# Kernel tuning notes

Measured on AMD Instinct MI355X. Metric: run time of the kernel, lower is better.

The kernel has to match this reference:

```python
"""Hybrid decoder trunk: DEPTH layers of a Hymba-style parallel-head-group block.

Each layer (pre-RMSNorm everywhere, plain residual adds):
  x = x + 1/2 * SwiGLU_1(RMSNorm(x))                    # macaron half-step FFN
  x = x + W_out [ norm(attn_group) || norm(rglru_group) ]  # parallel head groups
  x = x + 1/2 * SwiGLU_2(RMSNorm(x))                    # macaron half-step FFN
followed by one final RMSNorm.

The mixing block reads one normalised input through ONE combined projection whose
columns are partitioned into q | k | v (dilated attention, 8 heads x 64) and
x-branch | gate-branch (RG-LRU, 8 channel blocks x 64).

Inputs : x (BATCH, SEQ, D_MODEL) float32 plus per-layer parameters stacked on a
         leading DEPTH axis.
Output : (BATCH, SEQ, D_MODEL).
"""
import math
import jax, jax.numpy as jnp
from jax import lax

D_MODEL = 1024
BATCH = 16
SEQ = 2048
DEPTH = 4

D_MIX = D_MODEL
D_ATTN = D_MIX // 2
D_REC = D_MIX - D_ATTN
HEAD_DIM = 64
N_ATTN_HEADS = D_ATTN // HEAD_DIM
N_REC_BLOCKS = 8
REC_BLOCK = D_REC // N_REC_BLOCKS
CONV_WIDTH = 4
LRU_C = 8.0
DILATED_PATTERNS = ((128, 1), (512, 4), (2048, 16))
ROPE_THETA = 10000.0
D_FF = 256 * ((8 * D_MODEL // 3 + 255) // 256)
D_IN_PROJ = 3 * D_ATTN + 2 * D_REC
EPS = 1e-6


def rms_norm(x, g):
    xf = x.astype(jnp.float32)
    var = jnp.mean(xf * xf, axis=-1, keepdims=True)
    return (xf * lax.rsqrt(var + EPS) * g.astype(jnp.float32)).astype(x.dtype)


def swiglu_ffn(x, g, w_in, w_out):
    h = rms_norm(x, g) @ w_in
    gate, up = jnp.split(h, 2, axis=-1)
    return (jax.nn.silu(gate) * up) @ w_out


def rope_tables(seq):
    pos = jnp.arange(seq, dtype=jnp.float32)
    inv = ROPE_THETA ** (-jnp.arange(0, HEAD_DIM, 2, dtype=jnp.float32) / HEAD_DIM)
    ang = pos[:, None] * inv[None, :]
    return jnp.cos(ang), jnp.sin(ang)


def apply_rope(t, cos, sin):
    tf = t.astype(jnp.float32)
    half = HEAD_DIM // 2
    t1, t2 = tf[..., :half], tf[..., half:]
    c = cos[None, :, None, :]
    s = sin[None, :, None, :]
    return jnp.concatenate([t1 * c - t2 * s, t2 * c + t1 * s], axis=-1)


def dilated_band_attention(q, k, v, window, dilation):
    """Causal dilated sliding window: query t attends to t - j*dilation, j = 0..window/dilation.

    Keys are gathered by stride (positions split into `dilation` residue classes), then a
    banded causal attention of width steps = window/dilation runs inside each class in
    blocks of `steps` queries against [previous block | current block] keys.
    Returns unnormalised numerator (B,S,H,Dh), row max (B,S,H,1), denominator (B,S,H,1).
    """
    B, S, H, Dh = q.shape
    steps = window // dilation
    L = S // dilation
    nb = -(-L // steps)
    Lp = nb * steps

    def to_classes(t):
        return t.reshape(B, L, dilation, H, Dh).transpose(0, 2, 3, 1, 4)

    qc, kc, vc = to_classes(q), to_classes(k), to_classes(v)
    qc = jnp.pad(qc, ((0, 0), (0, 0), (0, 0), (0, Lp - L), (0, 0)))
    kc = jnp.pad(kc, ((0, 0), (0, 0), (0, 0), (steps, Lp - L), (0, 0)))
    vc = jnp.pad(vc, ((0, 0), (0, 0), (0, 0), (steps, Lp - L), (0, 0)))

    def band_keys(t):
        prev = t[:, :, :, :Lp].reshape(B, dilation, H, nb, steps, Dh)
        cur = t[:, :, :, steps:].reshape(B, dilation, H, nb, steps, Dh)
        return jnp.concatenate([prev, cur], axis=-2)

    q_blk = qc.reshape(B, dilation, H, nb, steps, Dh)
    k_blk, v_blk = band_keys(kc), band_keys(vc)

    scores = jnp.einsum('bdhnqc,bdhnkc->bdhnqk', q_blk, k_blk,
                        preferred_element_type=jnp.float32) / math.sqrt(Dh)
    qi = jnp.arange(steps)[:, None]
    kj = jnp.arange(2 * steps)[None, :]
    dist = qi + steps - kj
    key_idx = jnp.arange(nb)[:, None, None] * steps - steps + kj[None]
    valid = (dist >= 0)[None] & (dist <= steps)[None] & (key_idx >= 0)
    scores = jnp.where(valid, scores, -jnp.inf)
    m = jnp.max(scores, axis=-1, keepdims=True)
    p = jnp.exp(scores - m)
    s = jnp.sum(p, axis=-1, keepdims=True)
    num = jnp.einsum('bdhnqk,bdhnkc->bdhnqc', p, v_blk.astype(jnp.float32))

    def from_classes(t):
        c = t.shape[-1]
        t = t.reshape(B, dilation, H, Lp, c)[:, :, :, :L]
        return t.transpose(0, 3, 1, 2, 4).reshape(B, S, H, c)

    return from_classes(num), from_classes(m), from_classes(s)


def dilated_attention_group(q, k, v):
    nums, ms, ss = [], [], []
    for window, dilation in DILATED_PATTERNS:
        n_, m_, s_ = dilated_band_attention(q, k, v, window, dilation)
        nums.append(n_); ms.append(m_); ss.append(s_)
    m_all = jnp.maximum(jnp.maximum(ms[0], ms[1]), ms[2])
    ws = [jnp.exp(m_ - m_all) for m_ in ms]
    numer = nums[0] * ws[0] + nums[1] * ws[1] + nums[2] * ws[2]
    denom = ss[0] * ws[0] + ss[1] * ws[1] + ss[2] * ws[2]
    return numer / denom


def causal_depthwise_conv(x, w, b):
    C = x.shape[-1]
    out = lax.conv_general_dilated(
        x, w[:, None, :].astype(x.dtype), window_strides=(1,),
        padding=[(CONV_WIDTH - 1, 0)], dimension_numbers=('NWC', 'WIO', 'NWC'),
        feature_group_count=C)
    return out + b


def block_diag_linear(x, w, b):
    B, S, _ = x.shape
    xb = x.reshape(B, S, N_REC_BLOCKS, REC_BLOCK)
    return jnp.einsum('bsgi,gij->bsgj', xb, w).reshape(B, S, D_REC) + b


def rglru_group(xb, gb, conv_w, conv_b, w_a, b_a, w_x, b_x, lam):
    xr = causal_depthwise_conv(xb, conv_w, conv_b).astype(jnp.float32)
    r = jax.nn.sigmoid(block_diag_linear(xr, w_a.astype(jnp.float32), b_a.astype(jnp.float32)))
    i = jax.nn.sigmoid(block_diag_linear(xr, w_x.astype(jnp.float32), b_x.astype(jnp.float32)))
    log_a = -LRU_C * r * jax.nn.softplus(-lam.astype(jnp.float32))
    a = jnp.exp(log_a)
    u = jnp.sqrt(-jnp.expm1(2.0 * log_a)) * (i * xr)

    def combine(c1, c2):
        a1, b1 = c1
        a2, b2 = c2
        return a1 * a2, a2 * b1 + b2

    _, h = lax.associative_scan(combine, (a, u), axis=1)
    return h * jax.nn.gelu(gb.astype(jnp.float32))


def hybrid_mixer(x, norm_g, w_in, conv_w, conv_b, w_a, b_a, w_x, b_x, lam,
                 attn_out_g, rec_out_g, w_out, cos, sin):
    B, S, _ = x.shape
    h = rms_norm(x, norm_g)
    proj = h @ w_in
    q, k, v, xb, gb = jnp.split(
        proj, [D_ATTN, 2 * D_ATTN, 3 * D_ATTN, 3 * D_ATTN + D_REC], axis=-1)
    q = apply_rope(q.reshape(B, S, N_ATTN_HEADS, HEAD_DIM), cos, sin)
    k = apply_rope(k.reshape(B, S, N_ATTN_HEADS, HEAD_DIM), cos, sin)
    v = v.reshape(B, S, N_ATTN_HEADS, HEAD_DIM).astype(jnp.float32)
    y_attn = dilated_attention_group(q, k, v).reshape(B, S, D_ATTN)
    y_rec = rglru_group(xb, gb, conv_w, conv_b, w_a, b_a, w_x, b_x, lam)
    merged = jnp.concatenate(
        [rms_norm(y_attn, attn_out_g), rms_norm(y_rec, rec_out_g)], axis=-1).astype(x.dtype)
    return merged @ w_out


def setup_inputs(seed: int = 0) -> dict:
    key = jax.random.key(seed)
    ks = jax.random.split(key, 20)
    L = DEPTH

    def nrm(k, shape, scale):
        return jax.random.normal(k, shape, jnp.float32) * scale

    def gain(k, shape):
        return 1.0 + 0.02 * jax.random.normal(k, shape, jnp.float32)

    a0 = jax.random.uniform(ks[12], (L, D_REC), jnp.float32, minval=0.9, maxval=0.999)
    return {
        "x": nrm(ks[0], (BATCH, SEQ, D_MODEL), 1.0),
        "ffn1_norm": gain(ks[1], (L, D_MODEL)),
        "ffn1_w_in": nrm(ks[2], (L, D_MODEL, 2 * D_FF), D_MODEL ** -0.5),
        "ffn1_w_out": nrm(ks[3], (L, D_FF, D_MODEL), D_FF ** -0.5),
        "mix_norm": gain(ks[4], (L, D_MODEL)),
        "w_in": nrm(ks[5], (L, D_MODEL, D_IN_PROJ), D_MODEL ** -0.5),
        "conv_w": nrm(ks[6], (L, CONV_WIDTH, D_REC), CONV_WIDTH ** -0.5),
        "conv_b": nrm(ks[7], (L, D_REC), 0.01),
        "rg_w_a": nrm(ks[8], (L, N_REC_BLOCKS, REC_BLOCK, REC_BLOCK), REC_BLOCK ** -0.5),
        "rg_b_a": nrm(ks[9], (L, D_REC), 0.01),
        "rg_w_x": nrm(ks[10], (L, N_REC_BLOCKS, REC_BLOCK, REC_BLOCK), REC_BLOCK ** -0.5),
        "rg_b_x": nrm(ks[11], (L, D_REC), 0.01),
        "rg_lambda": jnp.log(a0) - jnp.log1p(-a0),
        "attn_out_norm": gain(ks[13], (L, D_ATTN)),
        "rec_out_norm": gain(ks[14], (L, D_REC)),
        "w_out": nrm(ks[15], (L, D_MIX, D_MODEL), D_MIX ** -0.5),
        "ffn2_norm": gain(ks[16], (L, D_MODEL)),
        "ffn2_w_in": nrm(ks[17], (L, D_MODEL, 2 * D_FF), D_MODEL ** -0.5),
        "ffn2_w_out": nrm(ks[18], (L, D_FF, D_MODEL), D_FF ** -0.5),
        "final_norm": gain(ks[19], (D_MODEL,)),
    }


def reference(x, ffn1_norm, ffn1_w_in, ffn1_w_out, mix_norm, w_in, conv_w, conv_b,
              rg_w_a, rg_b_a, rg_w_x, rg_b_x, rg_lambda, attn_out_norm, rec_out_norm,
              w_out, ffn2_norm, ffn2_w_in, ffn2_w_out, final_norm):
    cos, sin = rope_tables(x.shape[1])
    for l in range(DEPTH):
        x = x + 0.5 * swiglu_ffn(x, ffn1_norm[l], ffn1_w_in[l], ffn1_w_out[l])
        x = x + hybrid_mixer(x, mix_norm[l], w_in[l], conv_w[l], conv_b[l],
                             rg_w_a[l], rg_b_a[l], rg_w_x[l], rg_b_x[l], rg_lambda[l],
                             attn_out_norm[l], rec_out_norm[l], w_out[l], cos, sin)
        x = x + 0.5 * swiglu_ffn(x, ffn2_norm[l], ffn2_w_in[l], ffn2_w_out[l])
    return rms_norm(x, final_norm)
```

## Files before the change

kernel.hip:

```cpp
#include <hip/hip_runtime.h>
#include <hip/hip_cooperative_groups.h>
#include <cstdio>
#include <cstdint>
#include <cmath>
namespace cg = cooperative_groups;
namespace pg8 {
#define PG8_LAS __attribute__((address_space(3)))
typedef unsigned short bf16_t;
typedef short bf16x8 __attribute__((ext_vector_type(8)));
typedef float f32x4 __attribute__((ext_vector_type(4)));
typedef unsigned u32x4 __attribute__((ext_vector_type(4)));
constexpr int BM = 256, BK = 64, HALF = 128, HTB = HALF * BK * 2  , STAGE_BYTES = 8 * HTB, NXCD = 8, WGM = 8;

__host__ __device__ __forceinline__ int lds_byte(int r, int c) { const int st = (r >> 4) * 2 + (c >> 5), rr = r & 15, cc = c & 31, ob = rr * 64 + cc * 2; return st * 1024 + (ob ^ (((ob >> 9) & 1) << 5)); }
__host__ __device__ __forceinline__ void stage_rc(int b, int& R, int& C) { const int st = b / 1024, sb = b % 1024, swz = sb ^ (((sb >> 9) & 1) << 5); R = (st >> 1) * 16 + swz / 64; C = (st & 1) * 32 + (swz % 64) / 2; }
__host__ __device__ __forceinline__ int perm32(int rho) { const int n = rho >> 4, i = rho & 15; return 8 * (i >> 2) + 4 * n + (i & 3); }

struct Unit { int pm, pn; };
struct Gemm { const bf16_t* A; const bf16_t* Bt; int M, N, K; };

struct StaticOrder {
    int nM, nN, nwg, G, c;
    __host__ __device__ void init(int M, int N, int G_, int c_) { nM = M / BM; nN = N / BM; nwg = nM * nN; G = G_; c = c_; }
    __host__ __device__ bool next(int i, Unit& u) const {
// ... 181 lines not shown
                    bf16_t* prow = P + (size_t)row * ldp + u.pn * BM;
#pragma unroll
                    for (int bj = 0; bj < 2; ++bj) {
                        const f32x4 v0 = acc[ai][bj][m][0] * r, v1 = acc[ai][bj][m][1] * r;
                        u32x4 w; w.x = cvt_pk_bf16(v0[0], v0[1]); w.y = cvt_pk_bf16(v0[2], v0[3]); w.z = cvt_pk_bf16(v1[0], v1[1]); w.w = cvt_pk_bf16(v1[2], v1[3]);
                        *(u32x4*)(prow + bj * HALF + wc * 32 + 8 * fq) = w;
                    }
                }
        }
    }
};

struct MixOrder : StaticOrder {
    const float* ssqa; const float* ssqr; PG8_LAS float* rsb;
    typedef const __attribute__((address_space(1))) f32x4* gp_t;
    struct Pre { f32x4 a0, a1, r0, r1, r2, r3; };
    __device__ __forceinline__ void issue(const Unit& u, Pre& p) const {
        int t = threadIdx.x; asm volatile("" : "+v"(t));
        if (t < 256) { const int row = u.pm * BM + t; gp_t pa = (gp_t)(ssqa + (size_t)row * 8), pr = (gp_t)(ssqr + (size_t)row * 16);
            p.a0 = pa[0]; p.a1 = pa[1]; p.r0 = pr[0]; p.r1 = pr[1]; p.r2 = pr[2]; p.r3 = pr[3]; }
    }
    __device__ __forceinline__ void commit(const Unit& u, int ui, const Pre& p) const {
        int t = threadIdx.x; asm volatile("" : "+v"(t));
        if (t < 256) {
            const float sa = ((p.a0[0] + p.a0[1]) + (p.a0[2] + p.a0[3])) + ((p.a1[0] + p.a1[1]) + (p.a1[2] + p.a1[3]));
            const float sr = (((p.r0[0] + p.r0[1]) + (p.r0[2] + p.r0[3])) + ((p.r1[0] + p.r1[1]) + (p.r1[2] + p.r1[3]))) + (((p.r2[0] + p.r2[1]) + (p.r2[2] + p.r2[3])) + ((p.r3[0] + p.r3[1]) + (p.r3[2] + p.r3[3])));
            const float ra = 1.0f / sqrtf(sa * (1.0f / 512.0f) + 1e-6f), rr = 1.0f / sqrtf(sr * (1.0f / 512.0f) + 1e-6f);
            rsb[(ui & 1) * 256 + t] = rr; rsb[512 + (ui & 1) * 256 + t] = ra / rr;
        }
    }
    __device__ __forceinline__ void a_ready(const Unit& u, int ui) const { Pre p; issue(u, p); commit(u, ui, p); }
};
struct EpiResidMix {
    static constexpr bool PERM = true, AFTER_DRAIN = false; static constexpr int MID_T = 8;
    const float* base; float* out; bf16_t* xb; float* ssq; int ldc; const PG8_LAS float* rsb;
    __device__ __forceinline__ void mid(f32x4 (&acc)[2][2][4][2], int ui, int wr, int fr) const {
#pragma unroll
        for (int ai = 0; ai < 2; ++ai)
#pragma unroll
            for (int m = 0; m < 4; ++m) { const float q = rsb[512 + (ui & 1) * 256 + ai * HALF + wr * 64 + m * 16 + fr];
#pragma unroll
// ... 131 lines not shown
        PG8_STAGE(PG8_SB(0, 0), cB, voffB); PG8_STAGE(PG8_SB(0, 1), cB + hstep, voffB); PG8_STAGE(PG8_SA(0, 0), cA, voffA); PG8_STAGE(PG8_SA(0, 1), cA + hstep, voffA);
        if (wr == 1) PG8_BAR;
        PG8_WAIT_V(2); PG8_BAR;
        PG8_STAGE(PG8_SB(1, 0), cB + kstep, voffB); PG8_STAGE(PG8_SA(1, 0), cA + kstep, voffA); PG8_STAGE(PG8_SB(1, 1), cB + hstep + kstep, voffB);
        PG8_WAIT_V(6); PG8_BAR;
    } else {
        PG8_STAGE(PG8_SB(0, 0), cB, voffB); PG8_STAGE(PG8_SA(0, 0), cA, voffA); PG8_STAGE(PG8_SB(0, 1), cB + hstep, voffB); PG8_STAGE(PG8_SA(0, 1), cA + hstep, voffA);
        if (wr == 1) PG8_BAR;
        PG8_WAIT_V(4); PG8_BAR;
        PG8_STAGE(PG8_SB(1, 0), cB + kstep, voffB); PG8_STAGE(PG8_SA(1, 0), cA + kstep, voffA); PG8_STAGE(PG8_SB(1, 1), cB + hstep + kstep, voffB);
        PG8_WAIT_V(6); PG8_BAR;
    }
    for (;;) {
        const bool has_next = S.next(ui + 1, nxt);
        const char* nA = has_next ? (const char*)g.A + (size_t)nxt.pm * tstep : cA; const char* nB = has_next ? (const char*)g.Bt + (size_t)nxt.pn * tstep : cB;
        for (int t = 0; t < nt; t += 2) {
            const bool last = (t == nt - 2);
            const char* a1 = cA + (size_t)(t + 1) * kstep;
            const char* a2 = last ? nA : cA + (size_t)(t + 2) * kstep; const char* b2 = last ? nB : cB + (size_t)(t + 2) * kstep;
            const char* a3 = a2 + kstep; const char* b3 = b2 + kstep;
            if (last && has_next) S.a_ready_inloop(nxt, ui + 1);
            if constexpr (Epi::MID_T >= 0) { if (t == Epi::MID_T) E.mid(acc, ui, wr, fr); }
            if constexpr (SP2) {
            PG8_LDB(B0, 0, 0); PG8_LDB(B1, 0, 1); PG8_SCHED; PG8_LDA(At, 0, 0); PG8_STAGE(PG8_SA(1, 1), a1 + hstep, voffA);
            PG8_WAIT_V(8); PG8_WAIT_L(0); PG8_BAR; PG8_MMA(0, 0, At, B0); PG8_MMA(0, 1, At, B1); PG8_BAR; PG8_SCHED;
            PG8_LDA(At, 0, 1); PG8_STAGE(PG8_SB(0, 0), b2, voffB); PG8_STAGE(PG8_SB(0, 1), b2 + hstep, voffB); PG8_STAGE(PG8_SA(0, 0), a2, voffA);
            PG8_WAIT_V(8); PG8_WAIT_L(0); PG8_BAR; PG8_MMA(1, 0, At, B0); PG8_MMA(1, 1, At, B1); PG8_BAR; PG8_SCHED;
            PG8_LDB(B0, 1, 0); PG8_LDB(B1, 1, 1); PG8_SCHED; PG8_LDA(At, 1, 0); PG8_STAGE(PG8_SA(0, 1), a2 + hstep, voffA);
            PG8_WAIT_V(8); PG8_WAIT_L(0); PG8_BAR; PG8_MMA(0, 0, At, B0); PG8_MMA(0, 1, At, B1); PG8_BAR; PG8_SCHED;
            PG8_LDA(At, 1, 1); PG8_STAGE(PG8_SB(1, 0), b3, voffB); PG8_STAGE(PG8_SB(1, 1), b3 + hstep, voffB); PG8_STAGE(PG8_SA(1, 0), a3, voffA);
            PG8_WAIT_V(8); PG8_WAIT_L(0); PG8_BAR; PG8_MMA(1, 0, At, B0); PG8_MMA(1, 1, At, B1); PG8_BAR; PG8_SCHED;
            } else {
            PG8_LDB(B0, 0, 0); PG8_SCHED; PG8_LDA(At, 0, 0); PG8_STAGE(PG8_SA(1, 1), a1 + hstep, voffA);
            PG8_WAIT_L(8); PG8_BAR; PG8_WAIT_L(0); PG8_MMA(0, 0, At, B0); PG8_BAR; PG8_SCHED;
            PG8_LDB(B1, 0, 1); PG8_STAGE(PG8_SB(0, 0), b2, voffB);
            PG8_BAR; PG8_WAIT_L(0); PG8_MMA(0, 1, At, B1); PG8_BAR;
            PG8_LDA(At, 0, 1); PG8_STAGE(PG8_SA(0, 0), a2, voffA);
            PG8_BAR; PG8_WAIT_L(0); PG8_MMA(1, 0, At, B0); PG8_BAR; PG8_SCHED;
            PG8_STAGE(PG8_SB(0, 1), b2 + hstep, voffB);
            PG8_WAIT_V(6); PG8_BAR; PG8_MMA(1, 1, At, B1); PG8_BAR;
            PG8_LDB(B0, 1, 0); PG8_SCHED; PG8_LDA(At, 1, 0); PG8_STAGE(PG8_SA(0, 1), a2 + hstep, voffA);
            PG8_WAIT_L(8); PG8_BAR; PG8_WAIT_L(0); PG8_MMA(0, 0, At, B0); PG8_BAR; PG8_SCHED;
            PG8_LDB(B1, 1, 1); PG8_STAGE(PG8_SB(1, 0), b3, voffB);
            PG8_BAR; PG8_WAIT_L(0); PG8_MMA(0, 1, At, B1); PG8_BAR;
            PG8_LDA(At, 1, 1); PG8_STAGE(PG8_SA(1, 0), a3, voffA);
            PG8_BAR; PG8_WAIT_L(0); PG8_MMA(1, 0, At, B0); PG8_BAR; PG8_SCHED;
            PG8_STAGE(PG8_SB(1, 1), b3 + hstep, voffB);
            PG8_WAIT_V(6); PG8_BAR; PG8_MMA(1, 1, At, B1); PG8_BAR;
            }
        }
        if constexpr (ALIGN_EPI) { if (wr == 0) PG8_BAR; }
        if constexpr (!Epi::AFTER_DRAIN) { typename Sched::Pre pre; if (has_next) S.issue(nxt, pre); E(acc, cur, ui, wr, wc, fr, fq); if (has_next) S.commit(nxt, ui + 1, pre); S.done(cur); }
        if (!has_next) break;
#pragma unroll
        for (int a = 0; a < 2; ++a)
#pragma unroll
            for (int b = 0; b < 2; ++b)
#pragma unroll
                for (int m = 0; m < 4; ++m)
#pragma unroll
                    for (int n = 0; n < 2; ++n) acc[a][b][m][n] = (f32x4){0.f, 0.f, 0.f, 0.f};
        cur = nxt; cA = nA; cB = nB; ++ui;
        if constexpr (ALIGN_EPI) { if (wr == 1) PG8_BAR; }
    }
    PG8_WAIT_V(0);
// ... 8 lines not shown
#undef PG8_MMA
#undef PG8_WAIT_V
#undef PG8_WAIT_L
#undef PG8_BAR
#undef PG8_SCHED
}
}
#include <hip/hip_bf16.h>
#include <cmath>
namespace attn_body {
using bf16=__hip_bfloat16;
using bf16x8=__attribute__((ext_vector_type(8)))short;
using s16x4=__attribute__((ext_vector_type(4)))short;
using f32x16=__attribute__((ext_vector_type(16)))float;
using u32x4=__attribute__((ext_vector_type(4)))unsigned;
constexpr int BATCH=16,NHEAD=8,SEQ=2048,D=64,DM=2560,OPITCH=1024;
constexpr int NW=8,QBLK=32,QB=QBLK*NW,KVBLK=64,NQB=SEQ/QB;
constexpr int ATTN_PITCH=DM, ATTN_UNIT_ROWS=QB;
__device__ __forceinline__ int crow(int r,int hi){return (r&3)+8*(r>>2)+4*hi;}
#define SBAR() __builtin_amdgcn_sched_barrier(0)
__device__ __forceinline__ void cmask(f32x16&p0,f32x16&p1,int jb,int qrel,int hi){
  const float NEG=-INFINITY; int kb=64*jb+4*hi;
  #pragma unroll
  for(int r=0;r<16;++r){int kv=kb+(r&3)+8*(r>>2); if(kv>qrel)p0[r]=NEG; if(kv+32>qrel)p1[r]=NEG;}
}

constexpr int NSLOT=3, SLOTB=8192;
constexpr int TAB_TOP=2047, TAB_N=2320, TAB_COPYB=TAB_N*4, LDS_TAB=86016, LDS_TAB_END=LDS_TAB+4*TAB_COPYB;
constexpr int LDS_K=0, LDS_V=NSLOT*SLOTB, LDS_WS=2*NSLOT*SLOTB, LDS_OST=LDS_WS+NW*64*4, LDS_BYTES=LDS_OST+NW*4096;
constexpr float C2=0.125f*1.4426950408889634f;
__device__ __forceinline__ void glds16(const void*gsrc,unsigned lds_dst){unsigned keep;
// ... 173 lines not shown
  float rli[16];
  #pragma unroll
  for(int r=0;r<16;++r)rli[r]=__builtin_amdgcn_rcpf(wsf[32+crow(r,hi)]);
  bf16*Ow=O+(rowbase+q0+wid*QBLK)*OPITCH+h*D;
  { bf16*stg=(bf16*)(shm+LDS_OST)+wid*2048;
    #pragma unroll
    for(int r=0;r<16;++r){const int orow=crow(r,hi);
      #pragma unroll
      for(int d0=0;d0<2;++d0)stg[orow*64+d0*32+r32]=__float2bfloat16(o[d0][r]*rli[r]);}
    asm volatile("s_waitcnt lgkmcnt(0)":::"memory");
    #pragma unroll
    for(int i=0;i<4;++i){const int row=i*8+(lane>>3),ch=lane&7; const u32x4 v=*(const u32x4*)(stg+row*64+ch*8); ATTN_STORE16(Ow+(long)row*OPITCH+ch*8,v);
      float sq=0.f;
      #pragma unroll
      for(int e=0;e<4;++e){const float lo=__uint_as_float(v[e]<<16),hi2=__uint_as_float(v[e]&0xffff0000u); sq+=lo*lo+hi2*hi2;}
      sq+=__shfl_xor(sq,1); sq+=__shfl_xor(sq,2); sq+=__shfl_xor(sq,4);
      if(ch==0) SSQA[(rowbase+q0+wid*QBLK+row)*NHEAD+h]=sq; } }
  asm volatile("s_waitcnt lgkmcnt(0)\n\ts_barrier":::"memory");
  #undef DMA_K
  #undef DMA_V
  #undef BIAS
  #undef START
  #undef RESC
  #undef ROT
}
constexpr int ATTN_LDS_BYTES=LDS_TAB_END;
__device__ __forceinline__ void build_bias_table(char*shm){
  float*tab=(float*)(shm+LDS_TAB);
  int tid_l=threadIdx.x; asm volatile("":"+v"(tid_l));
  for(int idx=tid_l;idx<4*TAB_N;idx+=512){ const int a=idx/TAB_N,j=idx-a*TAB_N,d=TAB_TOP-(j+a);
    const int w=(d<=128?1:0)+(((d&3)==0&&d<=512)?1:0)+(((d&15)==0)?1:0);
// ... 13 lines not shown
  AttnUnit u;
  for(int i=0;S.next(i,u);++i){ S.a_ready(u); attn_unit<THRL>(u.bh/NHEAD,u.bh%NHEAD,u.qb,T.Q,T.K,T.V,T.O,T.SSQA,lds); S.done(u); }
}
#undef SBAR
#undef WAIT_BAR
}

#define GAS __attribute__((address_space(1)))
#define LAS __attribute__((address_space(3)))
typedef unsigned short bf16;
typedef unsigned v4u __attribute__((ext_vector_type(4)));
typedef float f32x4 __attribute__((ext_vector_type(4)));

constexpr int BATCH = 16, SEQ = 2048, DM = 1024, DEPTH = 4, M = BATCH * SEQ;
constexpr int DFF = 2816, NFF = 2 * DFF, DATT = 512, DREC = 512, NPROJ = 2560, NH = 8, HD = 64;
constexpr int NWAVES = 8, NTHR = 512;
constexpr float EPS = 1e-6f;
constexpr int LDS_BYTES = 147456;
constexpr int NCHUNK = 16, CHUNK = SEQ / NCHUNK;

constexpr size_t MiB = 1u << 20;
constexpr size_t WS_CTL = 0;
constexpr size_t WS_ROPE = 1 * MiB;
constexpr size_t WS_CARRY = 2 * MiB;
constexpr size_t WS_W = 4 * MiB;
constexpr size_t W_F1I = 0, W_F1O = W_F1I + (size_t)NFF * DM * 2, W_IN = W_F1O + (size_t)DM * DFF * 2, W_OUT = W_IN + (size_t)NPROJ * DM * 2,
                 W_F2I = W_OUT + (size_t)DM * DM * 2, W_F2O = W_F2I + (size_t)NFF * DM * 2, W_END = W_F2O + (size_t)DM * DFF * 2;
static_assert(W_END == 40 * MiB, "weights");
constexpr size_t WS_XB = WS_W + 4 * 40 * MiB;
constexpr size_t WS_HP = WS_XB + 64 * MiB;
constexpr size_t WS_MG = WS_HP + 176 * MiB;
constexpr size_t WS_A = WS_MG + 64 * MiB;
constexpr size_t WS_SSQ = WS_A + 4 * MiB;
constexpr size_t WS_END = WS_SSQ + 2 * MiB;
static_assert(WS_END <= 512 * MiB, "ws");

struct Args { const float* in[20]; float* out; unsigned char* ws; };

__device__ __forceinline__ unsigned f2bf(float f) { unsigned u = __builtin_bit_cast(unsigned, f); return (u + 0x7fffu + ((u >> 16) & 1u)) >> 16; }
__device__ __forceinline__ unsigned pk2(float lo, float hi) { return f2bf(lo) | (f2bf(hi) << 16); }
__device__ __forceinline__ float bflo(unsigned u) { return __uint_as_float(u << 16); }
__device__ __forceinline__ float bfhi(unsigned u) { return __uint_as_float(u & 0xffff0000u); }
__device__ __forceinline__ float wave_sum(float v) {
#pragma unroll
    for (int o = 1; o < 64; o <<= 1) v += __shfl_xor(v, o);
    return v;
}
__device__ __forceinline__ float sigmoid_f(float x) { return 1.0f / (1.0f + __expf(-x)); }
__device__ __forceinline__ float fsigmoid(float x) { return __builtin_amdgcn_rcpf(1.0f + __builtin_amdgcn_exp2f(-1.4426950408889634f * x)); }
__device__ __forceinline__ float fgelu_tanh(float x) { const float y = 0.7978845608028654f * (x + 0.044715f * x * x * x); const float t = 1.0f - 2.0f * __builtin_amdgcn_rcpf(__builtin_amdgcn_exp2f(2.8853900817779268f * y) + 1.0f); return 0.5f * x * (1.0f + t); }
__device__ __forceinline__ float gelu_tanh_f(float x) { const float y = 0.7978845608028654f * (x + 0.044715f * x * x * x); const float t = 1.0f - 2.0f / (__expf(2.0f * y) + 1.0f); return 0.5f * x * (1.0f + t); }

__device__ __forceinline__ int dst_row(int n, int mode) {
    if (mode == 1) { const int half = n >= DFF ? 1 : 0, nn = n - half * DFF; return (nn / 128) * 256 + half * 128 + (nn % 128); }
    if (mode == 2 && n < 1024) { const int d = n & 63, hn = d >> 5, dl = d & 31; return (n & ~63) + 32 * (dl >> 4) + 8 * ((dl >> 2) & 3) + 4 * hn + (dl & 3); }
    return n;
}
__device__ __forceinline__ void transpose_item(const float* W, int K, int N, bf16* WT, int mode, const float* gain, LAS float* scr, int item, int lane) {
    const int nblk = N / 32, kb = item / nblk, nb = item % nblk, k0 = 64 * kb, n0 = 32 * nb;
    { f32x4 wv[8];
// ... 114 lines not shown
        for (int kk = 0; kk < 2; ++kk) { const float* wsrc = ((nb >> 1) ? wx : wa) + ((size_t)g * 64 + 32 * kk + 8 * fq) * 64 + hf * 32 + 16 * (nb & 1) + fr;
            unsigned pk[4];
#pragma unroll
            for (int e = 0; e < 4; ++e) pk[e] = pk2(wsrc[(2 * e) * 64], wsrc[(2 * e + 1) * 64]);
            wb[nb][kk] = __builtin_bit_cast(rg_bf16x8, (v4u){pk[0], pk[1], pk[2], pk[3]}); }
    float gba[2], gbx[2], gsp[2];
#pragma unroll
    for (int cb = 0; cb < 2; ++cb) { const int cj = g * 64 + hf * 32 + 16 * cb + fr; gba[cb] = ba[cj]; gbx[cb] = bxp[cj]; const float lamj = lam[cj];
        gsp[cb] = -8.0f * 1.4426950408889634f * ((lamj > 0.f) ? __logf(1.0f + __expf(-lamj)) : (-lamj + __logf(1.0f + __expf(lamj)))); }
    const int ctt = tid >> 2, ch0 = (tid & 3) * 16;
    const size_t rowb = (size_t)b * SEQ;
    const bf16* xsrc = PBp + 1536 + g * 64 + ch0;
    const bf16* gsrc = PBp + 2048 + g * 64 + hf * 32 + (tid & 3) * 8;
    v4u xv[4][2]; v4u gv;
#define RG_PREFETCH(t0) do { _Pragma("unroll") for (int k = 0; k < 4; ++k) { const int tg = (t0) + ctt - 3 + k; \
        if (tg >= 0) { const bf16* p = xsrc + (rowb + tg) * NPROJ; xv[k][0] = *(const v4u*)p; xv[k][1] = *(const v4u*)(p + 8); } else { xv[k][0] = (v4u){0u, 0u, 0u, 0u}; xv[k][1] = (v4u){0u, 0u, 0u, 0u}; } } \
        gv = *(const v4u*)(gsrc + (rowb + (t0) + ctt) * NPROJ); } while (0)
    RG_PREFETCH(0);
    __syncthreads();
    const int sc = tid & 31, ss = tid >> 5;
#pragma unroll 1
    for (int ck = 0; ck < 16; ++ck) {
        const int t0 = ck * 128;
        {
            unsigned pkx[8];
#pragma unroll
            for (int q4 = 0; q4 < 4; ++q4) {
                f32x4 o = *(const LAS f32x4*)(CW + 4 * 64 + ch0 + q4 * 4);
#pragma unroll
                for (int k = 0; k < 4; ++k) { const f32x4 wv = *(const LAS f32x4*)(CW + k * 64 + ch0 + q4 * 4);
#pragma unroll
                    for (int e = 0; e < 4; ++e) { const int ch = q4 * 4 + e; const unsigned w = ((ch >> 3) ? xv[k][1] : xv[k][0])[(ch & 7) >> 1]; const float x = (ch & 1) ? bfhi(w) : bflo(w); o[e] = fmaf(wv[e], x, o[e]); } }
// ... 45 lines not shown
            const float yf = __uint_as_float(yb << 16); YSQ[(ss * 8 + k) * 33 + sc] = yf * yf; }
        __syncthreads();
        if (ss == 15) HIN[sc] = h;
        if (tid < 128) { float sq = 0.f;
#pragma unroll
            for (int c2 = 0; c2 < 32; ++c2) sq += YSQ[tid * 33 + c2];
            SSQRp[(rowb + t0 + tid) * 16 + g * 2 + hf] = sq; }
    }
    __syncthreads();
#undef RG_PREFETCH
}

typedef const __attribute__((address_space(4))) Args* KARGS_T;
#define PH_BEGIN int tid_ = threadIdx.x; asm volatile("" : "+v"(tid_)); int ll = l; asm volatile("" : "+s"(ll)); \
    KARGS_T ap = (KARGS_T)__builtin_amdgcn_kernarg_segment_ptr(); asm volatile("" : "+s"(ap)); unsigned char* ws = ap->ws; \
    const int tid = tid_, lane = tid & 63, wave = __builtin_amdgcn_readfirstlane(tid >> 6), gw = bx * NWAVES + wave, gt = bx * NTHR + tid; (void)lane; (void)gw; (void)gt; (void)ll;

#define x_in (ap->in[0])
#define X (ap->out)
#define XB ((bf16*)(ws + WS_XB))
#define HB ((bf16*)(ws + WS_HP))
#define PB ((bf16*)(ws + WS_HP))
#define MG ((bf16*)(ws + WS_MG))
#define SSQ ((float*)(ws + WS_SSQ))
#define SSQA ((float*)(ws + WS_A))
#define SSQR ((float*)(ws + WS_A + 2 * MiB))
#define ROPE_C ((float*)(ws + WS_ROPE))
#define ROPE_S (ROPE_C + SEQ * 32)
#define CARRY_P ((float*)(ws + WS_CARRY))
#define CARRY_E (CARRY_P + BATCH * NCHUNK * DREC)
#define Wf1i ((bf16*)(ws + WS_W + (size_t)ll * W_END + W_F1I))
// ... 17 lines not shown
#define rg_lam LP(12, DREC)
#define attn_g LP(13, DATT)
#define rec_g LP(14, DREC)
#define w_out LP(15, DM * DM)
#define f2_norm LP(16, DM)
#define f2_wi LP(17, DM * NFF)
#define f2_wo LP(18, DFF * DM)
#define Xsrc ((ll == 0) ? x_in : (const float*)X)
__global__ void __launch_bounds__(NTHR, 2) hymba_fwd(Args args) {
    extern __shared__ __attribute__((aligned(16))) unsigned char lds_raw[];
    LAS unsigned char* lds = (LAS unsigned char*)lds_raw;
    constexpr int G = 256; const int bx = blockIdx.x; __builtin_assume(bx >= 0 && bx < 256); constexpr int NGW = G * NWAVES, NGT = G * NTHR;
    volatile LAS unsigned* MISC = (volatile LAS unsigned*)(lds + 131072 + 320);
    if (threadIdx.x < 32) MISC[threadIdx.x] = 0u;
    __syncthreads();
    { KARGS_T ap0 = (KARGS_T)__builtin_amdgcn_kernarg_segment_ptr(); (void)xcd_barrier_post((unsigned*)(ap0->ws + WS_CTL) + 4096, MISC + 8); }
#define GSYNC() do { KARGS_T apb = (KARGS_T)__builtin_amdgcn_kernarg_segment_ptr(); asm volatile("" : "+s"(apb)); XcdBarrier b_; b_.bar = (unsigned*)(apb->ws + WS_CTL) + 4096; b_.x = xb_xcc_id(); b_.st = (volatile LAS unsigned*)(lds + 131072 + 320) + 8; xcd_barrier(b_); } while (0)
    { const int l = 0; PH_BEGIN
    for (int i = gt; i < SEQ * 32; i += NGT) { const int pos = i >> 5, d = i & 31; const float inv = powf(10000.0f, -(float)(2 * d) / 64.0f); const float ang = (float)pos * inv;
        ROPE_C[i] = cosf(ang); ROPE_S[i] = sinf(ang); }
      for (int m = gw; m < M; m += NGW) {
          const f32x4* xr = (const f32x4*)(x_in + (size_t)m * DM) + lane; f32x4 v[4]; float sq = 0.f;
#pragma unroll
          for (int j = 0; j < 4; ++j) { v[j] = xr[64 * j]; sq += (v[j].x * v[j].x + v[j].y * v[j].y) + (v[j].z * v[j].z + v[j].w * v[j].w); }
          sq = wave_sum(sq);
          unsigned long long* o8 = (unsigned long long*)(XB + (size_t)m * DM) + lane;
#pragma unroll
          for (int j = 0; j < 4; ++j) o8[64 * j] = (unsigned long long)pk2(v[j].x, v[j].y) | ((unsigned long long)pk2(v[j].z, v[j].w) << 32);
          if (lane < 16) SSQ[(size_t)m * 16 + lane] = (lane == 0) ? sq : 0.f;
      } }
    for (int l = 0; l < DEPTH; ++l) {
        { PH_BEGIN
            LAS float* scr = (LAS float*)(lds + wave * 16384);
            constexpr int I_FI = (DM / 64) * (NFF / 32), I_FO = (DFF / 64) * (DM / 32), I_IN = (DM / 64) * (NPROJ / 32), I_OUT = (DM / 64) * (DM / 32);
            constexpr int NIT = 2 * (I_FI + I_FO) + I_IN + I_OUT;
            for (int it = gw; it < NIT; it += NGW) {
                int r = it;
                if (r < I_FI) { transpose_item(f1_wi, DM, NFF, Wf1i, 1, f1_norm, scr, r, lane); continue; } r -= I_FI;
                if (r < I_FO) { transpose_item(f1_wo, DFF, DM, Wf1o, 0, nullptr, scr, r, lane); continue; } r -= I_FO;
                if (r < I_IN) { transpose_item(w_in, DM, NPROJ, Win, 2, mix_norm, scr, r, lane); continue; } r -= I_IN;
                if (r < I_OUT) { const int k0_ = 64 * (r / (DM / 32)); transpose_item(w_out, DM, DM, Wout, 0, (k0_ < 512) ? attn_g : (rec_g - 512), scr, r, lane); continue; } r -= I_OUT;
                if (r < I_FI) { transpose_item(f2_wi, DM, NFF, Wf2i, 1, f2_norm, scr, r, lane); continue; } r -= I_FI;
                transpose_item(f2_wo, DFF, DM, Wf2o, 0, nullptr, scr, r, lane);
            }
        }
    }
    cg::this_grid().sync();

    for (int l = 0; l < DEPTH; ++l) {
        { PH_BEGIN pg8::Gemm g{XB, Wf1i, M, NFF, DM}; pg8::RsOrder S; S.init(M, NFF, G, bx); S.ssq = SSQ; S.rsb = (LAS float*)(lds + 131072 + 1024); pg8::EpiSwiGLU E{HB, DFF, S.rsb};
          pg8::gemm_phase<pg8::EpiSwiGLU, pg8::RsOrder, true, true>(lds, g, S, E); }
        GSYNC();
        { PH_BEGIN pg8::Gemm g{HB, Wf1o, M, DM, DFF}; pg8::StaticOrder S; S.init(M, DM, G, bx); pg8::EpiResid2B E{XB, SSQ, DM, 0.5f};
          pg8::gemm_phase<pg8::EpiResid2B, pg8::StaticOrder, true, true>(lds, g, S, E); }
        GSYNC();
        { PH_BEGIN pg8::Gemm g{XB, Win, M, NPROJ, DM}; pg8::RsOrder S; S.init(M, NPROJ, G, bx); S.ssq = SSQ; S.rsb = (LAS float*)(lds + 131072 + 1024); pg8::EpiProj E{PB, NPROJ, S.rsb, ROPE_C, ROPE_S};
          pg8::gemm_phase<pg8::EpiProj, pg8::RsOrder, true, true>(lds, g, S, E); }
        GSYNC();
        { PH_BEGIN
          { const int vcu = (G % 8 == 0) ? (bx % 8) * (G / 8) + bx / 8 : bx;
            for (int un = vcu; un < BATCH * 16; un += G) rglru_unit(lds, un, PB, MG, SSQR, conv_w, conv_b, rg_wa, rg_ba, rg_wx, rg_bx, rg_lam); }
          attn_body::build_bias_table((char*)lds_raw);
          const attn_body::AttnTensors AT{(const attn_body::bf16*)PB, (const attn_body::bf16*)(PB + 512), (const attn_body::bf16*)(PB + 1024), (attn_body::bf16*)MG, SSQA};
          const attn_body::StaticOrder S((int)G, (int)bx);
          attn_body::attn_phase<attn_body::StaticOrder>((char*)lds_raw, AT, S); }
        GSYNC();
        { PH_BEGIN pg8::Gemm g{MG, Wout, M, DM, DM}; pg8::MixOrder S; S.init(M, DM, G, bx); S.ssqa = SSQA; S.ssqr = SSQR; S.rsb = (LAS float*)(lds + 131072 + 1024);
          pg8::EpiResidMixB E{XB, SSQ, DM, S.rsb};
          pg8::gemm_phase<pg8::EpiResidMixB, pg8::MixOrder, true, true>(lds, g, S, E); }
        GSYNC();
        { PH_BEGIN pg8::Gemm g{XB, Wf2i, M, NFF, DM}; pg8::RsOrder S; S.init(M, NFF, G, bx); S.ssq = SSQ; S.rsb = (LAS float*)(lds + 131072 + 1024); pg8::EpiSwiGLU E{HB, DFF, S.rsb};
          pg8::gemm_phase<pg8::EpiSwiGLU, pg8::RsOrder, true, true>(lds, g, S, E); }
        GSYNC();
        { PH_BEGIN pg8::Gemm g{HB, Wf2o, M, DM, DFF}; pg8::StaticOrder S; S.init(M, DM, G, bx); pg8::EpiResid2B E{XB, SSQ, DM, 0.5f};
          pg8::gemm_phase<pg8::EpiResid2B, pg8::StaticOrder, true, true>(lds, g, S, E); }
        GSYNC();
    }
    { const int l = 0; PH_BEGIN
        const float* fg = ap->in[19];
        for (int m = gw; m < M; m += NGW) {
            const v4u w0 = *(const v4u*)(XB + (size_t)m * DM + lane * 16), w1 = *(const v4u*)(XB + (size_t)m * DM + lane * 16 + 8);
            const unsigned ww[8] = {w0.x, w0.y, w0.z, w0.w, w1.x, w1.y, w1.z, w1.w};
            float v[16]; float sq = 0.f;
#pragma unroll
            for (int i = 0; i < 8; ++i) { v[2 * i] = bflo(ww[i]); v[2 * i + 1] = bfhi(ww[i]); sq += v[2 * i] * v[2 * i] + v[2 * i + 1] * v[2 * i + 1]; }
            const float r = 1.0f / sqrtf(wave_sum(sq) * (1.0f / DM) + EPS);
            f32x4* op = (f32x4*)(X + (size_t)m * DM + lane * 16); const f32x4* gp = (const f32x4*)(fg + lane * 16);
#pragma unroll
            for (int i = 0; i < 4; ++i) { const f32x4 g4 = gp[i]; op[i] = (f32x4){v[4 * i] * r * g4[0], v[4 * i + 1] * r * g4[1], v[4 * i + 2] * r * g4[2], v[4 * i + 3] * r * g4[3]}; }
        }
    }
}

extern "C" void kernel_launch(void* const* d_in, const int* in_sizes, int n_in, void* d_out, int out_size, void* d_ws, size_t ws_size, hipStream_t stream) {
    static int grid = 0;
// ... 20 lines not shown
```

Baseline: 5.974 ms.

## Add XCD-local grid barrier, remap block ids by XCC, pad projection pitch

```diff
diff --git a/kernel.hip b/kernel.hip
--- a/kernel.hip
+++ b/kernel.hip
@@ -219,17 +219,18 @@
 struct MixOrder : StaticOrder {
     const float* ssqa; const float* ssqr; PG8_LAS float* rsb;
     typedef const __attribute__((address_space(1))) f32x4* gp_t;
-    struct Pre { f32x4 a0, a1, r0, r1, r2, r3; };
+    struct Pre { f32x4 a0, a1, r0, r1; };
     __device__ __forceinline__ void issue(const Unit& u, Pre& p) const {
         int t = threadIdx.x; asm volatile("" : "+v"(t));
         if (t < 256) { const int row = u.pm * BM + t; gp_t pa = (gp_t)(ssqa + (size_t)row * 8), pr = (gp_t)(ssqr + (size_t)row * 16);
-            p.a0 = pa[0]; p.a1 = pa[1]; p.r0 = pr[0]; p.r1 = pr[1]; p.r2 = pr[2]; p.r3 = pr[3]; }
+            p.a0 = pa[0]; p.a1 = pa[1]; p.r0 = pr[0]; p.r1 = pr[1]; }
     }
     __device__ __forceinline__ void commit(const Unit& u, int ui, const Pre& p) const {
         int t = threadIdx.x; asm volatile("" : "+v"(t));
         if (t < 256) {
+            gp_t pr = (gp_t)(ssqr + (size_t)(u.pm * BM + t) * 16); const f32x4 r2 = pr[2], r3 = pr[3];
             const float sa = ((p.a0[0] + p.a0[1]) + (p.a0[2] + p.a0[3])) + ((p.a1[0] + p.a1[1]) + (p.a1[2] + p.a1[3]));
-            const float sr = (((p.r0[0] + p.r0[1]) + (p.r0[2] + p.r0[3])) + ((p.r1[0] + p.r1[1]) + (p.r1[2] + p.r1[3]))) + (((p.r2[0] + p.r2[1]) + (p.r2[2] + p.r2[3])) + ((p.r3[0] + p.r3[1]) + (p.r3[2] + p.r3[3])));
+            const float sr = (((p.r0[0] + p.r0[1]) + (p.r0[2] + p.r0[3])) + ((p.r1[0] + p.r1[1]) + (p.r1[2] + p.r1[3]))) + (((r2[0] + r2[1]) + (r2[2] + r2[3])) + ((r3[0] + r3[1]) + (r3[2] + r3[3])));
             const float ra = 1.0f / sqrtf(sa * (1.0f / 512.0f) + 1e-6f), rr = 1.0f / sqrtf(sr * (1.0f / 512.0f) + 1e-6f);
             rsb[(ui & 1) * 256 + t] = rr; rsb[512 + (ui & 1) * 256 + t] = ra / rr;
         }
@@ -391,13 +392,17 @@
     for (;;) {
         const bool has_next = S.next(ui + 1, nxt);
         const char* nA = has_next ? (const char*)g.A + (size_t)nxt.pm * tstep : cA; const char* nB = has_next ? (const char*)g.Bt + (size_t)nxt.pn * tstep : cB;
-        for (int t = 0; t < nt; t += 2) {
+        constexpr int NSEG = (Epi::MID_T >= 0) ? 2 : 1;
+#pragma unroll 1
+        for (int seg = 0; seg < NSEG; ++seg) {
+        const int t_lo = (seg == 0) ? 0 : Epi::MID_T, t_hi = (NSEG == 2 && seg == 0) ? Epi::MID_T : nt;
+        if constexpr (Epi::MID_T >= 0) { if (seg == 1) E.mid(acc, ui, wr, fr); }
+        for (int t = t_lo; t < t_hi; t += 2) {
             const bool last = (t == nt - 2);
             const char* a1 = cA + (size_t)(t + 1) * kstep;
             const char* a2 = last ? nA : cA + (size_t)(t + 2) * kstep; const char* b2 = last ? nB : cB + (size_t)(t + 2) * kstep;
             const char* a3 = a2 + kstep; const char* b3 = b2 + kstep;
             if (last && has_next) S.a_ready_inloop(nxt, ui + 1);
-            if constexpr (Epi::MID_T >= 0) { if (t == Epi::MID_T) E.mid(acc, ui, wr, fr); }
             if constexpr (SP2) {
             PG8_LDB(B0, 0, 0); PG8_LDB(B1, 0, 1); PG8_SCHED; PG8_LDA(At, 0, 0); PG8_STAGE(PG8_SA(1, 1), a1 + hstep, voffA);
             PG8_WAIT_V(8); PG8_WAIT_L(0); PG8_BAR; PG8_MMA(0, 0, At, B0); PG8_MMA(0, 1, At, B1); PG8_BAR; PG8_SCHED;
@@ -426,6 +431,7 @@
             PG8_WAIT_V(6); PG8_BAR; PG8_MMA(1, 1, At, B1); PG8_BAR;
             }
         }
+        }
         if constexpr (ALIGN_EPI) { if (wr == 0) PG8_BAR; }
         if constexpr (!Epi::AFTER_DRAIN) { typename Sched::Pre pre; if (has_next) S.issue(nxt, pre); E(acc, cur, ui, wr, wc, fr, fq); if (has_next) S.commit(nxt, ui + 1, pre); S.done(cur); }
         if (!has_next) break;
@@ -464,7 +470,7 @@
 using s16x4=__attribute__((ext_vector_type(4)))short;
 using f32x16=__attribute__((ext_vector_type(16)))float;
 using u32x4=__attribute__((ext_vector_type(4)))unsigned;
-constexpr int BATCH=16,NHEAD=8,SEQ=2048,D=64,DM=2560,OPITCH=1024;
+constexpr int BATCH=16,NHEAD=8,SEQ=2048,D=64,DM=2816,OPITCH=1024;
 constexpr int NW=8,QBLK=32,QB=QBLK*NW,KVBLK=64,NQB=SEQ/QB;
 constexpr int ATTN_PITCH=DM, ATTN_UNIT_ROWS=QB;
 __device__ __forceinline__ int crow(int r,int hi){return (r&3)+8*(r>>2)+4*hi;}
@@ -668,7 +674,7 @@
       float sq=0.f;
       #pragma unroll
       for(int e=0;e<4;++e){const float lo=__uint_as_float(v[e]<<16),hi2=__uint_as_float(v[e]&0xffff0000u); sq+=lo*lo+hi2*hi2;}
-      sq+=__shfl_xor(sq,1); sq+=__shfl_xor(sq,2); sq+=__shfl_xor(sq,4);
+      sq+=__uint_as_float((unsigned)__builtin_amdgcn_ds_swizzle((int)__float_as_uint(sq),0x041F)); sq+=__uint_as_float((unsigned)__builtin_amdgcn_ds_swizzle((int)__float_as_uint(sq),0x081F)); sq+=__uint_as_float((unsigned)__builtin_amdgcn_ds_swizzle((int)__float_as_uint(sq),0x101F));
       if(ch==0) SSQA[(rowbase+q0+wid*QBLK+row)*NHEAD+h]=sq; } }
   asm volatile("s_waitcnt lgkmcnt(0)\n\ts_barrier":::"memory");
   #undef DMA_K
@@ -712,6 +718,7 @@
 
 constexpr int BATCH = 16, SEQ = 2048, DM = 1024, DEPTH = 4, M = BATCH * SEQ;
 constexpr int DFF = 2816, NFF = 2 * DFF, DATT = 512, DREC = 512, NPROJ = 2560, NH = 8, HD = 64;
+constexpr int PPITCH = 2816;
 constexpr int NWAVES = 8, NTHR = 512;
 constexpr float EPS = 1e-6f;
 constexpr int LDS_BYTES = 147456;
@@ -740,8 +747,10 @@
 __device__ __forceinline__ float bflo(unsigned u) { return __uint_as_float(u << 16); }
 __device__ __forceinline__ float bfhi(unsigned u) { return __uint_as_float(u & 0xffff0000u); }
 __device__ __forceinline__ float wave_sum(float v) {
-#pragma unroll
-    for (int o = 1; o < 64; o <<= 1) v += __shfl_xor(v, o);
+    v += __uint_as_float((unsigned)__builtin_amdgcn_ds_swizzle((int)__float_as_uint(v), 0x041F)); v += __uint_as_float((unsigned)__builtin_amdgcn_ds_swizzle((int)__float_as_uint(v), 0x081F));
+    v += __uint_as_float((unsigned)__builtin_amdgcn_ds_swizzle((int)__float_as_uint(v), 0x101F)); v += __uint_as_float((unsigned)__builtin_amdgcn_ds_swizzle((int)__float_as_uint(v), 0x201F));
+    v += __uint_as_float((unsigned)__builtin_amdgcn_ds_swizzle((int)__float_as_uint(v), 0x401F));
+    { auto rr = __builtin_amdgcn_permlane32_swap(__float_as_uint(v), __float_as_uint(v), false, false); v = __uint_as_float(rr[0]) + __uint_as_float(rr[1]); }
     return v;
 }
 __device__ __forceinline__ float sigmoid_f(float x) { return 1.0f / (1.0f + __expf(-x)); }
@@ -886,8 +895,8 @@
     const bf16* gsrc = PBp + 2048 + g * 64 + hf * 32 + (tid & 3) * 8;
     v4u xv[4][2]; v4u gv;
 #define RG_PREFETCH(t0) do { _Pragma("unroll") for (int k = 0; k < 4; ++k) { const int tg = (t0) + ctt - 3 + k; \
-        if (tg >= 0) { const bf16* p = xsrc + (rowb + tg) * NPROJ; xv[k][0] = *(const v4u*)p; xv[k][1] = *(const v4u*)(p + 8); } else { xv[k][0] = (v4u){0u, 0u, 0u, 0u}; xv[k][1] = (v4u){0u, 0u, 0u, 0u}; } } \
-        gv = *(const v4u*)(gsrc + (rowb + (t0) + ctt) * NPROJ); } while (0)
+        if (tg >= 0) { const bf16* p = xsrc + (rowb + tg) * PPITCH; xv[k][0] = *(const v4u*)p; xv[k][1] = *(const v4u*)(p + 8); } else { xv[k][0] = (v4u){0u, 0u, 0u, 0u}; xv[k][1] = (v4u){0u, 0u, 0u, 0u}; } } \
+        gv = *(const v4u*)(gsrc + (rowb + (t0) + ctt) * PPITCH); } while (0)
     RG_PREFETCH(0);
     __syncthreads();
     const int sc = tid & 31, ss = tid >> 5;
@@ -963,7 +972,8 @@
 typedef const __attribute__((address_space(4))) Args* KARGS_T;
 #define PH_BEGIN int tid_ = threadIdx.x; asm volatile("" : "+v"(tid_)); int ll = l; asm volatile("" : "+s"(ll)); \
     KARGS_T ap = (KARGS_T)__builtin_amdgcn_kernarg_segment_ptr(); asm volatile("" : "+s"(ap)); unsigned char* ws = ap->ws; \
-    const int tid = tid_, lane = tid & 63, wave = __builtin_amdgcn_readfirstlane(tid >> 6), gw = bx * NWAVES + wave, gt = bx * NTHR + tid; (void)lane; (void)gw; (void)gt; (void)ll;
+    const int tid = tid_, lane = tid & 63, wave = __builtin_amdgcn_readfirstlane(tid >> 6), gw = bx * NWAVES + wave, gt = bx * NTHR + tid; (void)lane; (void)gw; (void)gt; (void)ll; \
+    unsigned mo_ = 131072 + 320 + 13 * 4; asm volatile("" : "+v"(mo_)); const int cx = __builtin_amdgcn_readfirstlane((int)*(volatile LAS unsigned*)(lds + mo_)); __builtin_assume(cx >= 0 && cx < 256); (void)cx;
 
 #define x_in (ap->in[0])
 #define X (ap->out)
@@ -1011,8 +1021,18 @@
     volatile LAS unsigned* MISC = (volatile LAS unsigned*)(lds + 131072 + 320);
     if (threadIdx.x < 32) MISC[threadIdx.x] = 0u;
     __syncthreads();
-    { KARGS_T ap0 = (KARGS_T)__builtin_amdgcn_kernarg_segment_ptr(); (void)xcd_barrier_post((unsigned*)(ap0->ws + WS_CTL) + 4096, MISC + 8); }
-#define GSYNC() do { KARGS_T apb = (KARGS_T)__builtin_amdgcn_kernarg_segment_ptr(); asm volatile("" : "+s"(apb)); XcdBarrier b_; b_.bar = (unsigned*)(apb->ws + WS_CTL) + 4096; b_.x = xb_xcc_id(); b_.st = (volatile LAS unsigned*)(lds + 131072 + 320) + 8; xcd_barrier(b_); } while (0)
+    { KARGS_T ap0 = (KARGS_T)__builtin_amdgcn_kernarg_segment_ptr(); unsigned* bar0 = (unsigned*)(ap0->ws + WS_CTL) + 4096; const unsigned xcc0 = xb_xcc_id();
+      if (threadIdx.x == 0) { MISC[10] = xb_add(&bar0[XB_XCNT(xcc0)], 1u); MISC[11] = xcc0; MISC[13] = blockIdx.x; } }
+    __syncthreads();
+#define XB_LOCAL(j) (3520 + 64 * (j))
+#define GSYNC() do { KARGS_T apb = (KARGS_T)__builtin_amdgcn_kernarg_segment_ptr(); asm volatile("" : "+s"(apb)); unsigned* bar_ = (unsigned*)(apb->ws + WS_CTL) + 4096; \
+    volatile LAS unsigned* M_ = (volatile LAS unsigned*)(lds + 131072 + 320); \
+    if (M_[12]) { asm volatile("s_waitcnt vmcnt(0)" ::: "memory"); __syncthreads(); \
+        if (threadIdx.x == 0) { const unsigned rd_ = M_[14] + 1u; M_[14] = rd_; unsigned* cnt_ = bar_ + XB_LOCAL(M_[15]); \
+            (void)xb_add(cnt_, 1u); XB_SPIN(xb_ld(cnt_) < rd_ * 32u, bar_); \
+            __builtin_amdgcn_fence(__ATOMIC_ACQUIRE, "agent"); asm volatile("s_waitcnt vmcnt(0)" ::: "memory"); } \
+        __syncthreads(); } \
+    else { XcdBarrier b_; b_.bar = bar_; b_.x = xb_xcc_id(); b_.st = M_ + 8; xcd_barrier(b_); } } while (0)
     { const int l = 0; PH_BEGIN
     for (int i = gt; i < SEQ * 32; i += NGT) { const int pos = i >> 5, d = i & 31; const float inv = powf(10000.0f, -(float)(2 * d) / 64.0f); const float ang = (float)pos * inv;
         ROPE_C[i] = cosf(ang); ROPE_S[i] = sinf(ang); }
@@ -1043,39 +1063,46 @@
         }
     }
     cg::this_grid().sync();
+    { KARGS_T ap0 = (KARGS_T)__builtin_amdgcn_kernarg_segment_ptr(); unsigned* bar0 = (unsigned*)(ap0->ws + WS_CTL) + 4096;
+      if (threadIdx.x == 0) { unsigned nz = 0u, ok = 1u, gi = 0u; const unsigned x = MISC[11];
+#pragma unroll 1
+          for (unsigned j = 0; j < 16; ++j) { const unsigned c = xb_ld(&bar0[XB_XCNT(j)]); if (c) { ++nz; if (c != 32u) ok = 0u; if (j < x) ++gi; } }
+          ok = (ok && nz == 8u) ? 1u : 0u;
+          MISC[12] = ok; MISC[13] = ok ? (MISC[10] * 8u + gi) : (unsigned)blockIdx.x; MISC[14] = 0u; MISC[15] = gi; }
+      __syncthreads(); }
 
     for (int l = 0; l < DEPTH; ++l) {
-        { PH_BEGIN pg8::Gemm g{XB, Wf1i, M, NFF, DM}; pg8::RsOrder S; S.init(M, NFF, G, bx); S.ssq = SSQ; S.rsb = (LAS float*)(lds + 131072 + 1024); pg8::EpiSwiGLU E{HB, DFF, S.rsb};
+        { PH_BEGIN pg8::Gemm g{XB, Wf1i, M, NFF, DM}; pg8::RsOrder S; S.init(M, NFF, G, cx); S.ssq = SSQ; S.rsb = (LAS float*)(lds + 131072 + 1024); pg8::EpiSwiGLU E{HB, DFF, S.rsb};
           pg8::gemm_phase<pg8::EpiSwiGLU, pg8::RsOrder, true, true>(lds, g, S, E); }
         GSYNC();
-        { PH_BEGIN pg8::Gemm g{HB, Wf1o, M, DM, DFF}; pg8::StaticOrder S; S.init(M, DM, G, bx); pg8::EpiResid2B E{XB, SSQ, DM, 0.5f};
+        { PH_BEGIN pg8::Gemm g{HB, Wf1o, M, DM, DFF}; pg8::StaticOrder S; S.init(M, DM, G, cx); pg8::EpiResid2B E{XB, SSQ, DM, 0.5f};
           pg8::gemm_phase<pg8::EpiResid2B, pg8::StaticOrder, true, true>(lds, g, S, E); }
         GSYNC();
-        { PH_BEGIN pg8::Gemm g{XB, Win, M, NPROJ, DM}; pg8::RsOrder S; S.init(M, NPROJ, G, bx); S.ssq = SSQ; S.rsb = (LAS float*)(lds + 131072 + 1024); pg8::EpiProj E{PB, NPROJ, S.rsb, ROPE_C, ROPE_S};
+        { PH_BEGIN pg8::Gemm g{XB, Win, M, NPROJ, DM}; pg8::RsOrder S; S.init(M, NPROJ, G, cx); S.ssq = SSQ; S.rsb = (LAS float*)(lds + 131072 + 1024); pg8::EpiProj E{PB, PPITCH, S.rsb, ROPE_C, ROPE_S};
           pg8::gemm_phase<pg8::EpiProj, pg8::RsOrder, true, true>(lds, g, S, E); }
         GSYNC();
         { PH_BEGIN
-          { const int vcu = (G % 8 == 0) ? (bx % 8) * (G / 8) + bx / 8 : bx;
+          { const int vcu = (cx % 8) * (G / 8) + cx / 8;
             for (int un = vcu; un < BATCH * 16; un += G) rglru_unit(lds, un, PB, MG, SSQR, conv_w, conv_b, rg_wa, rg_ba, rg_wx, rg_bx, rg_lam); }
           attn_body::build_bias_table((char*)lds_raw);
           const attn_body::AttnTensors AT{(const attn_body::bf16*)PB, (const attn_body::bf16*)(PB + 512), (const attn_body::bf16*)(PB + 1024), (attn_body::bf16*)MG, SSQA};
-          const attn_body::StaticOrder S((int)G, (int)bx);
+          const attn_body::StaticOrder S((int)G, (int)cx);
           attn_body::attn_phase<attn_body::StaticOrder>((char*)lds_raw, AT, S); }
         GSYNC();
-        { PH_BEGIN pg8::Gemm g{MG, Wout, M, DM, DM}; pg8::MixOrder S; S.init(M, DM, G, bx); S.ssqa = SSQA; S.ssqr = SSQR; S.rsb = (LAS float*)(lds + 131072 + 1024);
+        { PH_BEGIN pg8::Gemm g{MG, Wout, M, DM, DM}; pg8::MixOrder S; S.init(M, DM, G, cx); S.ssqa = SSQA; S.ssqr = SSQR; S.rsb = (LAS float*)(lds + 131072 + 1024);
           pg8::EpiResidMixB E{XB, SSQ, DM, S.rsb};
           pg8::gemm_phase<pg8::EpiResidMixB, pg8::MixOrder, true, true>(lds, g, S, E); }
         GSYNC();
-        { PH_BEGIN pg8::Gemm g{XB, Wf2i, M, NFF, DM}; pg8::RsOrder S; S.init(M, NFF, G, bx); S.ssq = SSQ; S.rsb = (LAS float*)(lds + 131072 + 1024); pg8::EpiSwiGLU E{HB, DFF, S.rsb};
+        { PH_BEGIN pg8::Gemm g{XB, Wf2i, M, NFF, DM}; pg8::RsOrder S; S.init(M, NFF, G, cx); S.ssq = SSQ; S.rsb = (LAS float*)(lds + 131072 + 1024); pg8::EpiSwiGLU E{HB, DFF, S.rsb};
           pg8::gemm_phase<pg8::EpiSwiGLU, pg8::RsOrder, true, true>(lds, g, S, E); }
         GSYNC();
-        { PH_BEGIN pg8::Gemm g{HB, Wf2o, M, DM, DFF}; pg8::StaticOrder S; S.init(M, DM, G, bx); pg8::EpiResid2B E{XB, SSQ, DM, 0.5f};
+        { PH_BEGIN pg8::Gemm g{HB, Wf2o, M, DM, DFF}; pg8::StaticOrder S; S.init(M, DM, G, cx); pg8::EpiResid2B E{XB, SSQ, DM, 0.5f};
           pg8::gemm_phase<pg8::EpiResid2B, pg8::StaticOrder, true, true>(lds, g, S, E); }
         GSYNC();
     }
     { const int l = 0; PH_BEGIN
         const float* fg = ap->in[19];
-        for (int m = gw; m < M; m += NGW) {
+        for (int j = 0; j < 16; ++j) { const int m = (cx % 8) * 4096 + ((cx / 8) * 8 + wave) * 16 + j;
             const v4u w0 = *(const v4u*)(XB + (size_t)m * DM + lane * 16), w1 = *(const v4u*)(XB + (size_t)m * DM + lane * 16 + 8);
             const unsigned ww[8] = {w0.x, w0.y, w0.z, w0.w, w1.x, w1.y, w1.z, w1.w};
             float v[16]; float sq = 0.f;
```

After: 5.925 ms. About the same (-0.8%).
